# Performance work log

Measured on AMD Instinct MI355X. Metric: run time of the kernel, lower is better.

## Reference

```python
import math
import jax
import jax.numpy as jnp
from jax import lax
import numpy as np


D_MODEL = 2048
BATCH = 1
SEQ = 8192
DEPTH = 4

GRID_W = 64
CTX_LEN = 256
D_MIX = D_MODEL
NORM_EPS = 1e-6

D_A = D_MIX // 4
A_HEADS = 4
A_HEAD_DIM = D_A // A_HEADS
A_CHUNK = 128

D_B = D_MIX // 4
B_HEADS = 4
B_KEY_DIM = D_B // B_HEADS
B_VAL_DIM = D_B // B_HEADS
B_CHUNK = 64

D_C = D_MIX // 2
C_HEADS = 4
C_HEAD_DIM = D_C // C_HEADS // 2
C_VAL_DIM = 2 * C_HEAD_DIM
Q_BLOCK = 128
ROPE_THETA = 10000.0
ROPE_AXIS_DIM = C_HEAD_DIM // 2

D_IN = 3 * D_A + 5 * D_B + 4 * D_C


def rms_norm(x, w):
    xf = x.astype(jnp.float32)
    y = xf * lax.rsqrt(jnp.mean(xf * xf, axis=-1, keepdims=True) + NORM_EPS)
    return (y * w.astype(jnp.float32)).astype(x.dtype)


def layer_norm(x, w, b):
    xf = x.astype(jnp.float32)
    mu = jnp.mean(xf, axis=-1, keepdims=True)
    xc = xf - mu
    var = jnp.mean(xc * xc, axis=-1, keepdims=True)
    return (xc * lax.rsqrt(var + NORM_EPS) * w.astype(jnp.float32) + b.astype(jnp.float32)).astype(x.dtype)


def split_columns(p):
    sizes = (D_A, D_A, D_A, D_B, D_B, D_B, D_B, D_B, D_C, D_C, D_C, D_C)
    idx = np.cumsum(sizes)[:-1].tolist()
    return jnp.split(p, idx, axis=-1)


def axial_rope_tables(seq):
    rows = seq // GRID_W
    row_ids = jnp.repeat(jnp.arange(rows, dtype=jnp.float32), GRID_W)
    col_ids = jnp.tile(jnp.arange(GRID_W, dtype=jnp.float32), rows)
    inv = ROPE_THETA ** (-jnp.arange(0, ROPE_AXIS_DIM, 2, dtype=jnp.float32) / ROPE_AXIS_DIM)
    ang_r = row_ids[:, None] * inv[None, :]
    ang_c = col_ids[:, None] * inv[None, :]
    return (jnp.cos(ang_r), jnp.sin(ang_r), jnp.cos(ang_c), jnp.sin(ang_c))


def rope_rotate(x, cos, sin):
    x1, x2 = jnp.split(x.astype(jnp.float32), 2, axis=-1)
    cos = cos[:, None, None, :]
    sin = sin[:, None, None, :]
    return jnp.concatenate([x1 * cos - x2 * sin, x2 * cos + x1 * sin], axis=-1)


def rope_2d(x, tabs):
    cos_r, sin_r, cos_c, sin_c = tabs
    x_row, x_col = jnp.split(x, 2, axis=-1)
    y = jnp.concatenate([rope_rotate(x_row, cos_r, sin_r), rope_rotate(x_col, cos_c, sin_c)], axis=-1)
    return y.astype(x.dtype)


def gmlp_branch(u, v, z, ln_w, ln_b, ws, bs):
    bsz, t, _ = v.shape
    u = jax.nn.gelu(u, approximate=False)
    v = layer_norm(jax.nn.gelu(v, approximate=False), ln_w, ln_b)
    vr = v.reshape(bsz, t // A_CHUNK, A_CHUNK, A_HEADS, A_HEAD_DIM)
    s = jnp.einsum('hts,bnshd->bnthd', ws, vr) + bs.T[None, None, :, :, None]
    s = s.reshape(bsz, t, D_A)
    return u * s * jax.nn.silu(z)


def hgrn_heads(a):
    bsz, t, _ = a.shape
    return a.reshape(bsz, t, B_HEADS, a.shape[-1] // B_HEADS)


def hgrn_gates(a, lb):
    af = a.astype(jnp.float32)
    logf = jnp.logaddexp(jnp.log(lb), jnp.log1p(-lb) + jax.nn.log_sigmoid(af))
    k = (1.0 - lb) * jax.nn.sigmoid(-af)
    return hgrn_heads(k), hgrn_heads(logf)


def hgrn2_chunk_scan(q, k, v, logf, state0):
    bsz, t, h, _ = q.shape
    dv = v.shape[-1]
    n = t // B_CHUNK

    def to_chunks(a):
        return a.astype(jnp.float32).reshape(bsz, n, B_CHUNK, h, a.shape[-1]).transpose(1, 0, 2, 3, 4)

    lower = jnp.tril(jnp.ones((B_CHUNK, B_CHUNK), dtype=bool))[None, :, :, None, None]

    def step(state, inp):
        qc, kc, vc, gc = inp
        b = jnp.cumsum(gc, axis=1)
        o_inter = jnp.einsum('bthk,bhkv->bthv', qc * jnp.exp(b), state)
        decay = jnp.exp(jnp.where(lower, b[:, :, None] - b[:, None, :], -jnp.inf))
        scores = jnp.einsum('bthk,bshk,btshk->bths', qc, kc, decay)
        o_intra = jnp.einsum('bths,bshv->bthv', scores, vc)
        b_last = b[:, -1]
        k_dec = kc * jnp.exp(b_last[:, None] - b)
        new_state = jnp.exp(b_last)[..., None] * state + jnp.einsum('bshk,bshv->bhkv', k_dec, vc)
        return new_state, o_inter + o_intra

    final, out = lax.scan(step, state0, (to_chunks(q), to_chunks(k), to_chunks(v), to_chunks(logf)))
    out = out.transpose(1, 0, 2, 3, 4).reshape(bsz, t, h, dv)
    return final, out


def hgrn_output(o, z, norm_w):
    bsz, t = o.shape[0], o.shape[1]
    o = rms_norm(o.astype(z.dtype), norm_w).reshape(bsz, t, D_B)
    return o * jax.nn.silu(z)


def diff_attend(q, k, v, lam):
    s = jnp.einsum('bqhmd,bkhmd->bhmqk', q * (C_HEAD_DIM ** -0.5), k).astype(jnp.float32)
    p = jax.nn.softmax(s, axis=-1)
    w = p[:, :, 0] - lam * p[:, :, 1]
    return jnp.einsum('bhqk,bkhe->bqhe', w.astype(v.dtype), v)


def diff_output(o, z, subln_w, lam_init):
    bsz, t = o.shape[0], o.shape[1]
    o = (rms_norm(o, subln_w) * (1.0 - lam_init)).reshape(bsz, t, D_C)
    return o * jax.nn.silu(z)


def hybrid_layer(x, xc, c, c_ctx, ada_w, ada_b, norm_w, w_in, g_ln_w, g_ln_b, g_ws, g_bs,
                 lb_fwd, lb_bwd, h_norm_w, lam_params, lam_init, subln_w, w_out, rope, ctx_out):
    bsz, t, _ = x.shape
    shift, scale, gate = jnp.split(jax.nn.silu(c) @ ada_w + ada_b, 3, axis=-1)
    shift_c, scale_c, gate_c = jnp.split(jax.nn.silu(c_ctx) @ ada_w + ada_b, 3, axis=-1)
    h = rms_norm(x, norm_w) * (1.0 + scale[:, None]) + shift[:, None]
    hc = rms_norm(xc, norm_w) * (1.0 + scale_c) + shift_c

    (a_u, a_v, a_z, b_q, b_i, b_ff, b_fb, b_z, c_q, c_k, c_v, c_z) = split_columns(h @ w_in)
    (ac_u, ac_v, ac_z, bc_q, bc_i, bc_ff, bc_fb, bc_z, cc_q, cc_k, cc_v, cc_z) = split_columns(hc @ w_in)

    y_a = gmlp_branch(a_u, a_v, a_z, g_ln_w, g_ln_b, g_ws, g_bs)

    qx, vx = hgrn_heads(jax.nn.silu(b_q)), hgrn_heads(b_i)
    kfx, gfx = hgrn_gates(b_ff, lb_fwd)
    kbx, gbx = hgrn_gates(b_fb, lb_bwd)
    qcx, vcx = hgrn_heads(jax.nn.silu(bc_q)), hgrn_heads(bc_i)
    kfc, gfc = hgrn_gates(bc_ff, lb_fwd)
    kbc, gbc = hgrn_gates(bc_fb, lb_bwd)
    flip = lambda a: jnp.flip(a, axis=1)
    s0 = jnp.zeros((bsz, B_HEADS, B_KEY_DIM, B_VAL_DIM), jnp.float32)
    s_fwd, oc_f = hgrn2_chunk_scan(qcx, kfc, vcx, gfc, s0)
    _, ox_f = hgrn2_chunk_scan(qx, kfx, vx, gfx, s_fwd)
    s_bwd, oc_b = hgrn2_chunk_scan(flip(qcx), flip(kbc), flip(vcx), flip(gbc), s0)
    _, ox_b = hgrn2_chunk_scan(flip(qx), flip(kbx), flip(vx), flip(gbx), s_bwd)
    y_b = hgrn_output(ox_f + flip(ox_b), b_z, h_norm_w)

    lp = lam_params.astype(jnp.float32)
    lam = jnp.exp(jnp.sum(lp[0] * lp[1])) - jnp.exp(jnp.sum(lp[2] * lp[3])) + lam_init
    n_ctx = xc.shape[1]
    q_lat = rope_2d(c_q.reshape(bsz, t, C_HEADS, 2, C_HEAD_DIM), rope)
    k_lat = rope_2d(c_k.reshape(bsz, t, C_HEADS, 2, C_HEAD_DIM), rope)
    v_lat = c_v.reshape(bsz, t, C_HEADS, C_VAL_DIM)
    q_ctx = cc_q.reshape(bsz, n_ctx, C_HEADS, 2, C_HEAD_DIM)
    k_ctx = cc_k.reshape(bsz, n_ctx, C_HEADS, 2, C_HEAD_DIM)
    v_ctx = cc_v.reshape(bsz, n_ctx, C_HEADS, C_VAL_DIM)
    keys = jnp.concatenate([k_lat, k_ctx], axis=1)
    vals = jnp.concatenate([v_lat, v_ctx], axis=1)
    nb = t // Q_BLOCK
    q_blocks = q_lat.reshape(bsz, nb, Q_BLOCK, C_HEADS, 2, C_HEAD_DIM).transpose(1, 0, 2, 3, 4, 5)
    o_blocks = lax.map(lambda qb: diff_attend(qb, keys, vals, lam), q_blocks)
    o_lat = o_blocks.transpose(1, 0, 2, 3, 4).reshape(bsz, t, C_HEADS, C_VAL_DIM)
    y_c = diff_output(o_lat, c_z, subln_w, lam_init)

    y = jnp.concatenate([y_a, y_b, y_c], axis=-1) @ w_out
    x_new = x + gate[:, None] * y

    if ctx_out:
        yc_a = gmlp_branch(ac_u, ac_v, ac_z, g_ln_w, g_ln_b, g_ws, g_bs)
        yc_b = hgrn_output(oc_f + flip(oc_b), bc_z, h_norm_w)
        yc_c = diff_output(diff_attend(q_ctx, k_ctx, v_ctx, lam), cc_z, subln_w, lam_init)
        yc = jnp.concatenate([yc_a, yc_b, yc_c], axis=-1) @ w_out
        xc = xc + gate_c * yc
    return x_new, xc


def setup_inputs(seed: int = 0) -> dict:
    key = jax.random.key(seed)
    ks = jax.random.split(key, 20)
    f32 = jnp.float32

    def nrm(k, shape, s):
        return jax.random.normal(k, shape, f32) * s

    return {
        'x': nrm(ks[0], (BATCH, SEQ, D_MODEL), 1.0),
        'c': nrm(ks[1], (BATCH, D_MODEL), 1.0),
        'ctx': nrm(ks[2], (BATCH, CTX_LEN, D_MODEL), 1.0),
        'c_ctx': nrm(ks[3], (D_MODEL,), 1.0),
        'ada_w': nrm(ks[4], (DEPTH, D_MODEL, 3 * D_MODEL), 0.5 * D_MODEL ** -0.5),
        'ada_b': nrm(ks[5], (DEPTH, 3 * D_MODEL), 0.02),
        'norm_w': 1.0 + nrm(ks[6], (DEPTH, D_MODEL), 0.02),
        'w_in': nrm(ks[7], (DEPTH, D_MODEL, D_IN), D_MODEL ** -0.5),
        'gmlp_ln_w': 1.0 + nrm(ks[8], (DEPTH, D_A), 0.02),
        'gmlp_ln_b': nrm(ks[9], (DEPTH, D_A), 0.02),
        'gmlp_ws': nrm(ks[10], (DEPTH, A_HEADS, A_CHUNK, A_CHUNK), A_CHUNK ** -0.5),
        'gmlp_bs': 1.0 + nrm(ks[11], (DEPTH, A_HEADS, A_CHUNK), 0.02),
        'hgrn_lower_bounds': nrm(ks[12], (2, DEPTH, D_B), 0.1),
        'hgrn_norm_w': 1.0 + nrm(ks[13], (DEPTH, B_VAL_DIM), 0.02),
        'diff_lambda': nrm(ks[14], (DEPTH, 4, C_HEAD_DIM), 0.1),
        'diff_subln_w': 1.0 + nrm(ks[15], (DEPTH, C_VAL_DIM), 0.02),
        'w_out': nrm(ks[16], (DEPTH, D_MIX, D_MODEL), D_MIX ** -0.5),
        'final_norm_w': 1.0 + nrm(ks[17], (D_MODEL,), 0.02),
    }


def reference(x, c, ctx, c_ctx, ada_w, ada_b, norm_w, w_in, gmlp_ln_w, gmlp_ln_b, gmlp_ws, gmlp_bs,
              hgrn_lower_bounds, hgrn_norm_w, diff_lambda, diff_subln_w, w_out, final_norm_w):
    rope = axial_rope_tables(x.shape[1])
    lb_soft = jax.nn.softmax(hgrn_lower_bounds.astype(jnp.float32), axis=1)
    lb_cum = jnp.cumsum(lb_soft, axis=1)
    lb_all = lb_cum - lb_cum[:, :1]
    xc = ctx
    for layer in range(DEPTH):
        lam_init = 0.8 - 0.6 * math.exp(-0.3 * layer)
        x, xc = hybrid_layer(x, xc, c, c_ctx, ada_w[layer], ada_b[layer], norm_w[layer], w_in[layer],
                             gmlp_ln_w[layer], gmlp_ln_b[layer], gmlp_ws[layer], gmlp_bs[layer],
                             lb_all[0, layer], lb_all[1, layer], hgrn_norm_w[layer], diff_lambda[layer],
                             lam_init, diff_subln_w[layer], w_out[layer], rope, layer < DEPTH - 1)
    return rms_norm(x, final_norm_w)
```

## Files before the change

kernel.hip:

```cpp
#include <hip/hip_runtime.h>
#include <hip/hip_bf16.h>
#include <hip/hip_cooperative_groups.h>
#include <cstdio>
#include <cstdint>
namespace cg = cooperative_groups;
__device__ __forceinline__ int tidx() { int t = threadIdx.x; asm volatile("" : "+v"(t)); return t; }
#define LAS __attribute__((address_space(3)))
namespace pg8 {
#define PG8_LAS __attribute__((address_space(3)))
typedef unsigned short bf16_t;
typedef short bf16x8 __attribute__((ext_vector_type(8)));
typedef float f32x4 __attribute__((ext_vector_type(4)));
typedef unsigned u32x4 __attribute__((ext_vector_type(4)));
constexpr int BM = 256, BK = 64, HALF = 128, HTB = HALF * BK * 2  , STAGE_BYTES = 8 * HTB, NXCD = 8, WGM = 8;

__host__ __device__ __forceinline__ int lds_byte(int r, int c) { const int st = (r >> 4) * 2 + (c >> 5), rr = r & 15, cc = c & 31, ob = rr * 64 + cc * 2; return st * 1024 + (ob ^ (((ob >> 9) & 1) << 5)); }
__host__ __device__ __forceinline__ void stage_rc(int b, int& R, int& C) { const int st = b / 1024, sb = b % 1024, swz = sb ^ (((sb >> 9) & 1) << 5); R = (st >> 1) * 16 + swz / 64; C = (st & 1) * 32 + (swz % 64) / 2; }
__host__ __device__ __forceinline__ int perm32(int rho) { const int n = rho >> 4, i = rho & 15; return 8 * (i >> 2) + 4 * n + (i & 3); }

struct Unit { int pm, pn; };
struct Gemm { const bf16_t* A; const bf16_t* Bt; int M, N, K; };

struct StaticOrder {
    int nM, nN, nwg, G, c;
// ... 74 lines not shown
            for (int n = 0; n < 2; ++n) gv[bj][n] = *(const f32x4*)(g + col0 + bj * HALF + n * 16);
#pragma unroll
        for (int ai = 0; ai < 2; ++ai) { f32x4 xin[4][2][2];
#pragma unroll
            for (int m = 0; m < 4; ++m) { const float* rowi = Xin + (size_t)(row0 + ai * HALF + m * 16) * 2048 + col0;
#pragma unroll
                for (int bj = 0; bj < 2; ++bj)
#pragma unroll
                    for (int n = 0; n < 2; ++n) xin[m][bj][n] = *(const f32x4*)(rowi + bj * HALF + n * 16); }
            asm volatile("" ::: "memory");
#pragma unroll
            for (int m = 0; m < 4; ++m) { float* rowp = X + (size_t)(row0 + ai * HALF + m * 16) * 2048 + col0;
#pragma unroll
                for (int bj = 0; bj < 2; ++bj)
#pragma unroll
                    for (int n = 0; n < 2; ++n) *(f32x4*)(rowp + bj * HALF + n * 16) = xin[m][bj][n] + gv[bj][n] * acc[ai][bj][m][n]; }
            asm volatile("" ::: "memory"); }
    }
};
struct MainOrder : StaticOrder {
    __device__ bool next(int i, Unit& u) const {
        if (!StaticOrder::next(i, u)) return false;
        if (u.pn >= 28 && u.pm >= 29) { const int j = (31 - u.pm) * 4 + (u.pn - 28); u.pm = 32; u.pn = (j < 6) ? j : 8 + (j - 6); }
        return true;
    }
};
struct TailOrder {
    int t;
    __device__ bool next(int i, Unit& u) const {
        if (i != 0 || t >= 32) return false;
        if (t < 2) { u.pm = 32; u.pn = 6 + t; } else if (t < 20) { u.pm = 32; u.pn = 14 + (t - 2); } else { const int j = t - 20; u.pm = 31 - (j >> 2); u.pn = 28 + (j & 3); }
        return true;
    }
    __device__ __forceinline__ void a_ready(const Unit&) const {}
    __device__ __forceinline__ void done(const Unit&) const {}
};
template <class Epi, class Sched, bool ALIGN_EPI = false, bool SP2 = false>
__device__ __forceinline__ void gemm_phase(PG8_LAS unsigned char* lds, const Gemm g, const Sched& S, const Epi& E) {
    const int tid = tidx(), wid = __builtin_amdgcn_readfirstlane(tid >> 6), lane = tid & 63, wr = wid >> 2, wc = wid & 3, fr = lane & 15, fq = lane >> 4;
    const int K = g.K, nt = K / BK;
    unsigned voffA[2], voffB[2];
#pragma unroll
    for (int i = 0; i < 2; ++i) { int R, C; stage_rc(tid * 16 + i * 8192, R, C); const int Rb = Epi::PERM ? ((R & ~31) + perm32(R & 31)) : R;
        voffA[i] = (unsigned)(R * K + C) * 2u; voffB[i] = (unsigned)(Rb * K + C) * 2u; }
    const size_t kstep = (size_t)(BK * 2);
    const size_t hstep = (size_t)HALF * K * 2;
    const size_t tstep = 2 * hstep;
    const unsigned ldsw = (unsigned)wid * 1024u;
    const int aoff = lds_byte(wr * 64 + fr, fq * 8), boff = lds_byte(wc * 32 + fr, fq * 8);
#define PG8_SA(b, h) (((b) * 2 + (h)) * HTB)
#define PG8_SB(b, h) ((4 + (b) * 2 + (h)) * HTB)
#define PG8_STAGE(bufoff, gbase, voff) do { _Pragma("unroll") for (int _i = 0; _i < 2; ++_i) \
        __builtin_amdgcn_global_load_lds((const unsigned*)((const char*)(gbase) + (voff)[_i]), (PG8_LAS unsigned*)(lds + (bufoff) + ldsw + _i * 8192), 16, 0, 0); } while (0)
#define PG8_LDA(dst, b, h) do { _Pragma("unroll") for (int m = 0; m < 4; ++m) _Pragma("unroll") for (int k = 0; k < 2; ++k) dst[m][k] = *(const PG8_LAS bf16x8*)(lds + PG8_SA(b, h) + aoff + m * 2048 + k * 1024); } while (0)
#define PG8_LDB(dst, b, h) do { _Pragma("unroll") for (int n = 0; n < 2; ++n) _Pragma("unroll") for (int k = 0; k < 2; ++k) dst[n][k] = *(const PG8_LAS bf16x8*)(lds + PG8_SB(b, h) + boff + n * 2048 + k * 1024); } while (0)
#define PG8_MMA(ai, bj, At, Bt) do { __builtin_amdgcn_s_setprio(1); _Pragma("unroll") for (int m = 0; m < 4; ++m) _Pragma("unroll") for (int n = 0; n < 2; ++n) _Pragma("unroll") for (int k = 0; k < 2; ++k) \
        acc[ai][bj][m][n] = __builtin_amdgcn_mfma_f32_16x16x32_bf16(Bt[n][k], At[m][k], acc[ai][bj][m][n], 0, 0, 0); __builtin_amdgcn_s_setprio(0); } while (0)
#define PG8_WAIT_V(n) asm volatile("s_waitcnt vmcnt(" #n ")" ::: "memory")
#define PG8_WAIT_L(n) asm volatile("s_waitcnt lgkmcnt(" #n ")" ::: "memory")
#define PG8_BAR __builtin_amdgcn_s_barrier()
#define PG8_SCHED __builtin_amdgcn_sched_barrier(0)
    Unit cur, nxt; int ui = 0;
    if (!S.next(0, cur)) return;
    f32x4 acc[2][2][4][2];
#pragma unroll
    for (int a = 0; a < 2; ++a)
// ... 273 lines not shown
  bf16x8 kr0, kr1, vr0, vr1, vr2, vr3;
#define KLOAD(k0) do { kr0 = St::ld8(&Kh[(long)((k0) + sr) * LDK + sc]); kr1 = St::ld8(&Kh[(long)((k0) + 32 + sr) * LDK + sc]); } while (0)
#define VLOAD(k0) do { vr0 = St::ld8(&Vh[(long)((k0) + sr) * LDK + sc]); vr1 = St::ld8(&Vh[(long)((k0) + 32 + sr) * LDK + sc]); \
    vr2 = St::ld8(&Vh[(long)((k0) + sr) * LDK + 128 + sc]); vr3 = St::ld8(&Vh[(long)((k0) + 32 + sr) * LDK + 128 + sc]); } while (0)
#define KWRITE(b) do { *(bf16x8*)(K_lds + (b) * 16384 + KSWZ(sr, sc * 2)) = kr0; *(bf16x8*)(K_lds + (b) * 16384 + KSWZ(32 + sr, sc * 2)) = kr1; } while (0)
#define VWRITE(b) do { *(bf16x8*)(V_lds + ((b) * 2) * 16384 + vst0) = vr0; *(bf16x8*)(V_lds + ((b) * 2) * 16384 + vst1) = vr1; \
    *(bf16x8*)(V_lds + ((b) * 2 + 1) * 16384 + vst1) = vr2; *(bf16x8*)(V_lds + ((b) * 2 + 1) * 16384 + vst0) = vr3; } while (0)
#define QKH(P, b) do { P = f32x16{}; _Pragma("unroll") for (int d0 = 0; d0 < 8; ++d0) { const int cb = (d0 * 16 + hi * 8) * 2; \
    const bf16x8 kf = *reinterpret_cast<const bf16x8*>(K_lds + (b) * 16384 + KSWZ(32 * kh + r32, cb)); P = __builtin_amdgcn_mfma_f32_32x32x16_bf16(kf, qr[d0], P, 0, 0, 0); } } while (0)
#define PK4(P, BASE, OUT) do { unsigned a0 = cvtpk(P[BASE + 0], P[BASE + 1]), a1 = cvtpk(P[BASE + 2], P[BASE + 3]);   \
    unsigned b0 = cvtpk(P[BASE + 4], P[BASE + 5]), b1 = cvtpk(P[BASE + 6], P[BASE + 7]);                              \
    auto r0 = __builtin_amdgcn_permlane32_swap(a0, b0, false, false); auto r1 = __builtin_amdgcn_permlane32_swap(a1, b1, false, false); \
    u32x4 w = {r0[0], r1[0], r0[1], r1[1]}; OUT = *reinterpret_cast<bf16x8*>(&w); } while (0)
  const int NT = seq / KVBLK;
  f32x16 pc, pn; pn = f32x16{};
  bf16x8 q0 = {}, q1 = {}, q2 = {}, q3 = {};
  char* XC0 = XCH;
  KLOAD(0); VLOAD(0); asm volatile("s_waitcnt vmcnt(0)" ::: "memory"); KWRITE(0); VWRITE(0);
  KLOAD(KVBLK); VLOAD(KVBLK); asm volatile("s_waitcnt vmcnt(0)" ::: "memory"); KWRITE(1); VWRITE(1);
  __syncthreads();
  QKH(pc, 0);
  KLOAD((2 < NT ? 2 : NT - 1) * KVBLK);
  __syncthreads();
  for (int j = 0; j < NT; ++j) {
    const int b = j & 1;
    PvT T;
    pv2_issue<2, 3>(T, vb0 + (b ^ 1) * 32768);
    QKH(pn, b ^ 1);
    float ps = 0.f;
#pragma unroll
    for (int r = 0; r < 16; ++r) { pc[r] = __builtin_amdgcn_exp2f(fmaf(pc[r], C, mC)); ps += pc[r]; }
    l_reg += ps;
    pv2_mma(o[2], o[3], T, q0, q1, q2, q3);
    pv2_issue<0, 1>(T, vb0 + (b ^ 1) * 32768);
    bf16x8 own0, own1; PK4(pc, 0, own0); PK4(pc, 8, own1);
    *(bf16x8*)(XC0 + b * 16384 + ((wid * 2 + 0) * 64 + lane) * 16) = own0; *(bf16x8*)(XC0 + b * 16384 + ((wid * 2 + 1) * 64 + lane) * 16) = own1;
    KWRITE(b);
    pv2_mma(o[0], o[1], T, q0, q1, q2, q3);
    __syncthreads();
    VWRITE(b ^ 1);
    { const int kt = (j + 3 < NT) ? j + 3 : NT - 1, vt = (j + 2 < NT) ? j + 2 : NT - 1; KLOAD(kt * KVBLK); VLOAD(vt * KVBLK); }
    q0 = own0; q1 = own1;
    q2 = *(const bf16x8*)(XC0 + b * 16384 + (((wid ^ 4) * 2 + 0) * 64 + lane) * 16); q3 = *(const bf16x8*)(XC0 + b * 16384 + (((wid ^ 4) * 2 + 1) * 64 + lane) * 16);
    pc = pn;
  }
  { PvT T; const int vl = vb0 + ((NT - 1) & 1) * 32768;
    pv2_issue<2, 3>(T, vl); pv2_mma(o[2], o[3], T, q0, q1, q2, q3); pv2_issue<0, 1>(T, vl); pv2_mma(o[0], o[1], T, q0, q1, q2, q3); }
  l_reg += __shfl_xor(l_reg, 32);
  if (hi == 0) LI[kh * 128 + rg * 32 + r32] = l_reg;
  __syncthreads();
  float rli[16];
#pragma unroll
  for (int r = 0; r < 16; ++r) { const int row = rg * 32 + crow(r, hi); rli[r] = __builtin_amdgcn_rcpf(LI[row] + LI[128 + row]); }
  float* Ow = Ob + (long)(rg * 32) * LDO + kh * 128;
#pragma unroll
  for (int r = 0; r < 16; ++r) { const int orow = crow(r, hi);
    for (int d0 = 0; d0 < 4; ++d0) Ow[(long)orow * LDO + d0 * 32 + r32] = o[d0][r] * rli[r]; }
#undef KLOAD
#undef VLOAD
#undef KWRITE
#undef VWRITE
#undef QKH
#undef PK4
}
}
#define XB_TMO      128
#define XB_XCNT(j)  (256  + 64 * (j))
#define XB_XSUB(j)  (1280 + 64 * (j))
#define XB_XGEN(j)  (2304 + 64 * (j))
#define XB_TOP      3328
#define XB_TOPGEN   3392
#define XCD_BAR_WORDS 3456
#define XB_SPIN_CAP (1u << 18)

__device__ __forceinline__ unsigned xb_ld(unsigned* p)              { return __hip_atomic_load(p, __ATOMIC_RELAXED, __HIP_MEMORY_SCOPE_AGENT); }
__device__ __forceinline__ unsigned xb_add(unsigned* p, unsigned v) { return __hip_atomic_fetch_add(p, v, __ATOMIC_RELAXED, __HIP_MEMORY_SCOPE_AGENT); }
__device__ __forceinline__ unsigned xb_xcc_id() { return (unsigned)__builtin_amdgcn_s_getreg((3 << 11) | 20) & 0xFu; }
#define XB_SPIN(cond, bar) do { unsigned _sp = 0; while (cond) { __builtin_amdgcn_s_sleep(1); \
    if ((++_sp & 255u) == 0u) { if (xb_ld(&(bar)[XB_TMO])) break; if (_sp > XB_SPIN_CAP) { atomicAdd(&(bar)[XB_TMO], 1u); break; } } } } while (0)

// ... 29 lines not shown
        __builtin_amdgcn_s_waitcnt(0);
        unsigned nloc = b.st[0], nx = b.st[1];
        if (nloc == 0u) { xcd_barrier_complete(bar, b.x, nloc, nx); b.st[0] = nloc; b.st[1] = nx; }
        const unsigned old = xb_add(&bar[XB_XSUB(b.x)], 1u);
        const unsigned gen = old / nloc;
        if (old + 1u == (gen + 1u) * nloc) {
            __builtin_amdgcn_fence(__ATOMIC_RELEASE, "agent");
            asm volatile("s_waitcnt vmcnt(0)" ::: "memory");
            const unsigned og = xb_add(&bar[XB_TOP], 1u);
            const unsigned tg = og / nx;
            if (og + 1u == (tg + 1u) * nx) xb_add(&bar[XB_TOPGEN], 1u);
            else XB_SPIN(xb_ld(&bar[XB_TOPGEN]) == tg, bar);
            __builtin_amdgcn_fence(__ATOMIC_ACQUIRE, "agent");
            xb_add(&bar[XB_XGEN(b.x)], 1u);
            asm volatile("s_waitcnt vmcnt(0)" ::: "memory");
        } else {
            XB_SPIN(xb_ld(&bar[XB_XGEN(b.x)]) == gen, bar);
            __builtin_amdgcn_fence(__ATOMIC_ACQUIRE, "agent");
            asm volatile("s_waitcnt vmcnt(0)" ::: "memory");
        }
    }
    __syncthreads();
}

typedef unsigned short u16;
typedef short s8v __attribute__((ext_vector_type(8)));
typedef float f16v __attribute__((ext_vector_type(16)));
typedef float f4v __attribute__((ext_vector_type(4)));
typedef unsigned u2v __attribute__((ext_vector_type(2)));
constexpr int TL = 8192, TC = 256, TT = TL + TC, DM = 2048, DIN = 8192, PST = 8256;
constexpr int C_AU = 0, C_AV = 512, C_AZ = 1024, C_BQ = 1536, C_BI = 2048, C_BFF = 2560, C_BFB = 3072, C_BZ = 3584, C_CQ = 4096, C_CK = 5120, C_CV = 6144, C_CZ = 7168;
constexpr float EPS = 1e-6f;
constexpr int NCH = 132;
constexpr int CW_KMAX = XCD_BAR_WORDS, CW_SPLIT = CW_KMAX + 64, CTL_WORDS = CW_SPLIT + 4 * 17 * 64;
constexpr size_t WS_WIN = 0, WS_WOUT = WS_WIN + (size_t)4 * 8192 * 2048 * 2, WS_X = WS_WOUT + (size_t)4 * 2048 * 2048 * 2, WS_H = WS_X + (size_t)TT * DM * 4,
                 WS_P = WS_H + (size_t)TT * DM * 2, WS_Y = WS_P + (size_t)TT * PST * 2, WS_AO = WS_Y + (size_t)TT * DM * 2, WS_ST = WS_AO + (size_t)TT * DM * 4,
                 WS_DT = WS_ST + (size_t)2 * NCH * 4 * 16384 * 4, WS_MOD = WS_DT + (size_t)2 * NCH * 4 * 128 * 4, WS_LB = WS_MOD + (size_t)4 * 2 * 6144 * 4,
                 WS_LAM = WS_LB + (size_t)2 * 4 * 512 * 4, WS_CTL = WS_LAM + 256, WS_END = WS_CTL + (size_t)CTL_WORDS * 4;
constexpr int LDS_BYTES = 144 * 1024;
#ifndef PROBE_DUP
#define PROBE_DUP 0
#endif
struct Params { const float* in[18]; float* out; unsigned char* ws; };

__device__ __forceinline__ unsigned f2bf(float f) { unsigned u = __float_as_uint(f); return (u + 0x7fffu + ((u >> 16) & 1u)) >> 16; }
__device__ __forceinline__ unsigned pk2(float lo, float hi) { return f2bf(lo) | (f2bf(hi) << 16); }
__device__ __forceinline__ float bf2f(unsigned h) { return __uint_as_float(h << 16); }
__device__ __forceinline__ float bflo(unsigned w) { return __uint_as_float(w << 16); }
__device__ __forceinline__ float bfhi(unsigned w) { return __uint_as_float(w & 0xffff0000u); }
__device__ __forceinline__ float wave_sum(float v) {
#pragma unroll
    for (int o = 1; o < 64; o <<= 1) v += __shfl_xor(v, o);
    return v;
}
__device__ __forceinline__ int crow(int r, int hi) { return (r & 3) + 8 * (r >> 2) + 4 * hi; }
__device__ __forceinline__ float silu_f(float x) { return x * __builtin_amdgcn_rcpf(1.f + __expf(-x)); }
template <int K> __device__ __forceinline__ void mma32(f16v& acc, const LAS u16* A, int lda, const LAS u16* B, int ldb, int lane) {
    const LAS u16* a = A + (lane & 31) * lda + (lane >> 5) * 8; const LAS u16* b = B + (lane & 31) * ldb + (lane >> 5) * 8;
    s8v av[K / 16], bv[K / 16];
#pragma unroll
    for (int k = 0; k < K / 16; ++k) { av[k] = *(const LAS s8v*)(a + 16 * k); bv[k] = *(const LAS s8v*)(b + 16 * k); }
#pragma unroll
    for (int k = 0; k < K / 16; ++k) acc = __builtin_amdgcn_mfma_f32_32x32x16_bf16(av[k], bv[k], acc, 0, 0, 0);
}
template <int K> __device__ __forceinline__ void mma16(f4v& acc, const LAS u16* A, int lda, const LAS u16* B, int ldb, int lane) {
    const LAS u16* a = A + (lane & 15) * lda + (lane >> 4) * 8; const LAS u16* b = B + (lane & 15) * ldb + (lane >> 4) * 8;
    s8v av[K / 32], bv[K / 32];
// ... 275 lines not shown
    }
    LAS float* red = (LAS float*)L;
#pragma unroll
    for (int r = 0; r < 16; ++r) red[(w * 16 + r) * 64 + lane] = acc[r];
    __syncthreads();
    if (w < 2) { float xc[16], gc;
        gc = gate_c[n0 + (lane & 31)];
#pragma unroll
        for (int r = 0; r < 16; ++r) xc[r] = Xcin[(size_t)(r0 + 32 * w + crow(r, lane >> 5)) * DM + n0 + (lane & 31)];
        asm volatile("" ::: "memory");
#pragma unroll
        for (int r = 0; r < 16; ++r) { float s = 0.f;
#pragma unroll
            for (int q = 0; q < 4; ++q) s += red[((q * 2 + w) * 16 + r) * 64 + lane];
            const int row = TL + r0 + 32 * w + crow(r, lane >> 5), col = n0 + (lane & 31);
            X[(size_t)row * DM + col] = xc[r] + gc * s; } }
    __syncthreads();
}

__device__ __forceinline__ void split_arrive(unsigned* w  , unsigned xcc, unsigned nloc, int tid) {
    asm volatile("s_waitcnt vmcnt(0)" ::: "memory");
    __syncthreads();
    if (tid == 0) {
        const unsigned old = xb_add(&w[64 * xcc], 1u);
        if (old + 1u == nloc) { __builtin_amdgcn_fence(__ATOMIC_RELEASE, "agent"); asm volatile("s_waitcnt vmcnt(0)" ::: "memory"); (void)xb_add(&w[64 * 16], 1u); }
    }
}
__device__ __forceinline__ void split_wait(unsigned* w, unsigned nx, int tid) {
    if (tid == 0) { unsigned sp = 0; while (xb_ld(&w[64 * 16]) < nx) { __builtin_amdgcn_s_sleep(1); if (++sp > (1u << 22)) break; }
        __builtin_amdgcn_fence(__ATOMIC_ACQUIRE, "agent"); asm volatile("s_waitcnt vmcnt(0)" ::: "memory"); }
    __syncthreads();
}

__global__ void __launch_bounds__(512, 2) mega(Params p) {
    extern __shared__ __attribute__((aligned(16))) unsigned char lds[];
    cg::grid_group grid = cg::this_grid();
    LAS unsigned char* L = (LAS unsigned char*)lds;
    int tid = tidx(), lane = tid & 63, wave = tid >> 6; const int bid = blockIdx.x, G = gridDim.x;
    int gw = bid * 8 + wave; const int ngw = G * 8;
#define RETID() do { tid = tidx(); lane = tid & 63; wave = tid >> 6; gw = bid * 8 + wave; } while (0)
    unsigned char* ws = p.ws;
    volatile LAS unsigned* bst = (volatile LAS unsigned*)(L + LDS_BYTES - 16);
    if (tid < 4) bst[tid] = 0u;
    __syncthreads();
    XcdBarrier xbar = xcd_barrier_post((unsigned*)(ws + WS_CTL), bst);
#define GSYNC() xcd_barrier(xbar)
    u16* WIN = (u16*)(ws + WS_WIN); u16* WOUT = (u16*)(ws + WS_WOUT); float* X = (float*)(ws + WS_X); u16* H = (u16*)(ws + WS_H);
    u16* P = (u16*)(ws + WS_P); u16* Y = (u16*)(ws + WS_Y); float* AO = (float*)(ws + WS_AO); float* ST = (float*)(ws + WS_ST); float* DT = (float*)(ws + WS_DT);
    float* MOD = (float*)(ws + WS_MOD); float* LB = (float*)(ws + WS_LB); float* LAM = (float*)(ws + WS_LAM);

for (int rep_ = 0; rep_ < (PROBE_DUP == 7 ? 2 : 1); ++rep_) {
    { LAS float* scr = (LAS float*)(L + wave * 8448);
      for (int it = gw; it < 40960; it += ngw) {
          if (it < 32768) { const int l = it >> 13; transpose_item(p.in[7] + (size_t)l * 2048 * 8192, 2048, 8192, WIN + (size_t)l * 8192 * 2048, scr, it & 8191, lane, true); }
          else { const int r = it - 32768, l = r >> 11; transpose_item(p.in[16] + (size_t)l * 2048 * 2048, 2048, 2048, WOUT + (size_t)l * 2048 * 2048, scr, r & 2047, lane, false); } }
      __syncthreads();
      LAS float* red = (LAS float*)L;
      for (int it = bid; it < 768; it += G) { const int l = it / 192, col0 = (it % 192) * 32;
          const int c4 = tid & 7, kp = tid >> 3;
          const float* wp = p.in[4] + (size_t)l * 2048 * 6144 + col0 + c4 * 4;
          float4 a = {0.f, 0.f, 0.f, 0.f}, b = {0.f, 0.f, 0.f, 0.f};
#pragma unroll 16
          for (int kk = 0; kk < 32; ++kk) { const int k = 32 * kp + kk; const float sa = silu_f(p.in[1][k]), sb = silu_f(p.in[3][k]);
              const float4 wv = *(const float4*)(wp + (size_t)k * 6144);
              a.x += sa * wv.x; a.y += sa * wv.y; a.z += sa * wv.z; a.w += sa * wv.w; b.x += sb * wv.x; b.y += sb * wv.y; b.z += sb * wv.z; b.w += sb * wv.w; }
          LAS float* rp = red + (kp * 8 + c4) * 8;
          rp[0] = a.x; rp[1] = a.y; rp[2] = a.z; rp[3] = a.w; rp[4] = b.x; rp[5] = b.y; rp[6] = b.z; rp[7] = b.w;
          __syncthreads();
          if (tid < 64) { const int col = tid & 31, src = tid >> 5; float s = 0.f;
              for (int q = 0; q < 64; ++q) s += red[(q * 8 + (col >> 2)) * 8 + src * 4 + (col & 3)];
              MOD[((size_t)l * 2 + src) * 6144 + col0 + col] = s + p.in[5][(size_t)l * 6144 + col0 + col]; }
          __syncthreads(); }
      if (bid == G - 1) {
          for (int i = tid; i < 1024; i += 512) { const int d = i >> 9, c = i & 511; const float* lbp = p.in[12] + (size_t)d * 4 * 512 + c;
              const float v0 = lbp[0], v1 = lbp[512], v2 = lbp[1024], v3 = lbp[1536]; const float mx = fmaxf(fmaxf(v0, v1), fmaxf(v2, v3));
              const float e0 = __expf(v0 - mx), e1 = __expf(v1 - mx), e2 = __expf(v2 - mx), e3 = __expf(v3 - mx), inv = 1.f / (e0 + e1 + e2 + e3);
              float* o = LB + (size_t)d * 4 * 512 + c; o[0] = 0.f; o[512] = e1 * inv; o[1024] = (e1 + e2) * inv; o[1536] = (e1 + e2 + e3) * inv; }
          if (wave < 4) { const float* lp = p.in[14] + (size_t)wave * 4 * 128;
              const float s1 = wave_sum(lp[lane] * lp[128 + lane] + lp[64 + lane] * lp[128 + 64 + lane]);
              const float s2 = wave_sum(lp[256 + lane] * lp[384 + lane] + lp[256 + 64 + lane] * lp[384 + 64 + lane]);
              const float li = 0.8f - 0.6f * expf(-0.3f * (float)wave);
              if (lane == 0) { LAM[wave] = expf(s1) - expf(s2) + li; LAM[4 + wave] = li; } } }
    }
    grid.sync();

}

    if (PROBE_DUP == 8) { for (int q_ = 0; q_ < 20; ++q_) GSYNC(); }
    for (int l = 0; l < 4; ++l) {
        const float* mod = MOD + (size_t)l * 2 * 6144;
for (int rep_ = 0; rep_ < (PROBE_DUP == 1 ? 2 : 1); ++rep_) {
        RETID();
        { const float* nw = p.in[6] + (size_t)l * DM;
          for (int row = gw; row < TT; row += ngw) {
              const float4* xr = (const float4*)(l == 0 ? (row < TL ? p.in[0] + (size_t)row * DM : p.in[2] + (size_t)(row - TL) * DM) : X + (size_t)row * DM) + lane; float4 v[8]; float ss = 0.f;
#pragma unroll
              for (int j = 0; j < 8; ++j) { v[j] = xr[64 * j]; ss += v[j].x * v[j].x + v[j].y * v[j].y + v[j].z * v[j].z + v[j].w * v[j].w; }
              const float r = rsqrtf(wave_sum(ss) * (1.f / DM) + EPS);
              const float* md = mod + (row >= TL ? 6144 : 0);
              uint2* hp = (uint2*)(H + (size_t)row * DM) + lane;
#pragma unroll
              for (int j = 0; j < 8; ++j) { const int col = 4 * (lane + 64 * j); const float4 w4 = *(const float4*)(nw + col), sc = *(const float4*)(md + 2048 + col), sh = *(const float4*)(md + col);
                  uint2 o; o.x = pk2(v[j].x * r * w4.x * (1.f + sc.x) + sh.x, v[j].y * r * w4.y * (1.f + sc.y) + sh.y);
                  o.y = pk2(v[j].z * r * w4.z * (1.f + sc.z) + sh.z, v[j].w * r * w4.w * (1.f + sc.w) + sh.w); hp[64 * j] = o; } } }
        GSYNC();

}
        { pg8::Gemm g{H, WIN + (size_t)l * 8192 * 2048, TT, DIN, DM}; pg8::MainOrder S; S.init(TL, DIN, G, bid);
          pg8::EpiProj E{P};
          pg8::gemm_phase<pg8::EpiProj, pg8::MainOrder, true, true>(L, g, S, E); }
        RETID();
        { unsigned* sw_ = (unsigned*)(ws + WS_CTL) + CW_SPLIT + l * 17 * 64;
          split_arrive(sw_, xbar.x, bst[0], tid);
          if (bid < 32) { pg8::Gemm g{H, WIN + (size_t)l * 8192 * 2048, TT, DIN, DM}; pg8::TailOrder S{bid}; pg8::EpiProj E{P};
              pg8::gemm_phase<pg8::EpiProj, pg8::TailOrder, true, true>(L, g, S, E); }
          else { split_wait(sw_, bst[1], tid);
              const float* LB0 = LB + (size_t)l * 512; const float* LB1 = LB + (size_t)(4 + l) * 512;
              for (int it = bid - 32; it < 264 + 528; it += G - 32) { RETID();
                  if (it < 264) gmlp_item(P, p.in[8] + (size_t)l * 512, p.in[9] + (size_t)l * 512, p.in[10] + (size_t)l * 4 * 16384, p.in[11] + (size_t)l * 512, Y, it >> 2, it & 3, L, tid);
                  else { const int r = it - 264; hgrn_a_item(P, LB0, LB1, ST, DT, r >> 2, r & 3, L, tid); } } } }
        GSYNC();
        RETID();
        { float mx = 0.f;
// ... 29 lines not shown
                  if (it < 512 && G == 256) { const int rnd = it >> 8, wg = it & 255; item = ((wg & 7) << 6) | (rnd * 32 + (wg >> 3)); }
                  attn_item(P, AO, (const unsigned*)(ws + WS_CTL) + CW_KMAX + l * 8, item, (char*)lds); __syncthreads(); } }
              else { const int r = it - 528; hgrn_c_item(P, LB0, LB1, ST, p.in[13] + (size_t)l * 128, Y, r >> 2, r & 3, L, tid); } } }
        GSYNC();

}
for (int rep_ = 0; rep_ < (PROBE_DUP == 6 ? 2 : 1); ++rep_) {
        RETID();
        { const float lam = LAM[l], li1 = 1.f - LAM[4 + l]; const float* sw = p.in[15] + (size_t)l * 256;
          const int nrow = (l < 3) ? TT : TL;
          const bool side = (l < 3) && (G >= 32);
          const int apn = side ? (G - 16) * 8 : ngw;
          if (side && bid >= G - 16) { RETID(); const int r = 512 + (bid - (G - 16)); hgrn_c_item(P, LB + (size_t)l * 512, LB + (size_t)(4 + l) * 512, ST, p.in[13] + (size_t)l * 128, Y, r >> 2, r & 3, L, tid); }
          else
          { const float4 s4 = *(const float4*)(sw + lane * 4); const int vh = lane >> 5, e = (lane & 31) * 4, lim = nrow * 4;
            for (int it0 = gw; it0 < lim; it0 += 4 * apn) {
                float4 o0[4], o1[4]; uint2 zw[4];
#pragma unroll
                for (int q = 0; q < 4; ++q) { const int it = it0 + q * apn; const int itc = it < lim ? it : it0; const int row = itc >> 2, h = itc & 3;
                    o0[q] = *(const float4*)(AO + (size_t)row * DM + (h * 4 + vh) * 128 + e); o1[q] = *(const float4*)(AO + (size_t)row * DM + (h * 4 + 2 + vh) * 128 + e);
                    zw[q] = *(const uint2*)(P + (size_t)row * PST + C_CZ + h * 256 + lane * 4); }
                asm volatile("" ::: "memory");
#pragma unroll
                for (int q = 0; q < 4; ++q) { const int it = it0 + q * apn; const int row = it >> 2, h = it & 3;
                    const float d0 = o0[q].x - lam * o1[q].x, d1 = o0[q].y - lam * o1[q].y, d2 = o0[q].z - lam * o1[q].z, d3 = o0[q].w - lam * o1[q].w;
                    const float rs = rsqrtf(wave_sum(d0 * d0 + d1 * d1 + d2 * d2 + d3 * d3) * (1.f / 256.f) + EPS) * li1;
                    uint2 o; o.x = pk2(d0 * rs * s4.x * bflo(zw[q].x), d1 * rs * s4.y * bfhi(zw[q].x)); o.y = pk2(d2 * rs * s4.z * bflo(zw[q].y), d3 * rs * s4.w * bfhi(zw[q].y));
                    if (it < lim) *(uint2*)(Y + (size_t)row * DM + 1024 + h * 256 + lane * 4) = o; } } } }
        GSYNC();

}
        RETID();
        if (l < 3) { for (int rep_ = 0; rep_ < (PROBE_DUP == 9 ? 3 : 1); ++rep_) for (int tile = bid; tile < 256; tile += G) ctx_out_tile(Y, WOUT + (size_t)l * 2048 * 2048, l == 0 ? p.in[2] : X + (size_t)TL * DM, rep_ == 0 ? X : AO, mod + 6144 + 4096, tile, L, tid); }
        { const int M2 = TL;
          pg8::Gemm g{Y, WOUT + (size_t)l * 2048 * 2048, M2, DM, DM}; pg8::StaticOrder S; S.init(M2, DM, G, bid);
          pg8::EpiOut E{X, l == 0 ? p.in[0] : X, mod};
          pg8::gemm_phase<pg8::EpiOut, pg8::StaticOrder, true, true>(L, g, S, E); }
        GSYNC();
    }
    RETID();
    { const float* fw = p.in[17];
      for (int row = gw; row < TL; row += ngw) {
          const float4* xr = (const float4*)(X + (size_t)row * DM) + lane; float4 v[8]; float ss = 0.f;
#pragma unroll
          for (int j = 0; j < 8; ++j) { v[j] = xr[64 * j]; ss += v[j].x * v[j].x + v[j].y * v[j].y + v[j].z * v[j].z + v[j].w * v[j].w; }
          const float r = rsqrtf(wave_sum(ss) * (1.f / DM) + EPS);
          float4* op = (float4*)(p.out + (size_t)row * DM) + lane;
#pragma unroll
          for (int j = 0; j < 8; ++j) { const float4 w4 = *(const float4*)(fw + 4 * (lane + 64 * j)); op[64 * j] = make_float4(v[j].x * r * w4.x, v[j].y * r * w4.y, v[j].z * r * w4.z, v[j].w * r * w4.w); } } }
}

extern "C" void kernel_launch(void* const* d_in, const int* in_sizes, int n_in, void* d_out, int out_size, void* d_ws, size_t ws_size, hipStream_t stream) {
    static int grid = 0;
    if (grid == 0) {
        if (n_in != 18 || out_size != TL * DM || ws_size < WS_END) { fprintf(stderr, "kernel_launch: unexpected shapes (n_in %d out %d ws %zu need %zu)\n", n_in, out_size, ws_size, (size_t)WS_END); grid = -1; return; }
        int dev = 0, cus = 0, per_cu = 0;
        (void)hipGetDevice(&dev); (void)hipDeviceGetAttribute(&cus, hipDeviceAttributeMultiprocessorCount, dev);
        if (hipFuncSetAttribute((const void*)mega, hipFuncAttributeMaxDynamicSharedMemorySize, LDS_BYTES) != hipSuccess) { fprintf(stderr, "kernel_launch: hipFuncSetAttribute failed\n"); grid = -1; return; }
        (void)hipOccupancyMaxActiveBlocksPerMultiprocessor(&per_cu, (const void*)mega, 512, LDS_BYTES);
        if (per_cu < 1) per_cu = 1;
        grid = cus * per_cu;
        fprintf(stderr, "kernel_launch: grid %d (cus %d x %d)\n", grid, cus, per_cu);
    }
    if (grid < 0) return;
    if (hipMemsetAsync((char*)d_ws + WS_CTL, 0, (size_t)CTL_WORDS * 4, stream) != hipSuccess) { fprintf(stderr, "kernel_launch: memset failed\n"); return; }
    Params p{};
    for (int i = 0; i < 18; ++i) p.in[i] = (const float*)d_in[i];
    p.out = (float*)d_out; p.ws = (unsigned char*)d_ws;
    void* args[] = {&p};
    hipError_t e = hipLaunchCooperativeKernel((const void*)mega, dim3(grid), dim3(512), args, LDS_BYTES, stream);
    if (e != hipSuccess) fprintf(stderr, "kernel_launch: cooperative launch failed: %s (grid %d)\n", hipGetErrorString(e), grid);
}
```

Before: 4.535 ms.

## Fuse output GEMM with next-layer norm via per-panel counters; reschedule PV MMA

When the grid is exactly 256 blocks spread 32 per XCD across 8 XCDs, each block takes one fixed 256x256 output-projection panel. A per-row-panel arrival counter then lets the block run the next layer's adaLN RMSNorm, or the final norm, on its own rows without a separate grid-wide phase and barrier. The context-row norm uses a second split barrier. The attention inner loop also moves the second half of the PV issue and MMA to after the sync and Q-fragment exchange. This adds spin-waits and new control words, and the fused path only runs when the launch topology matches.

After: 4.479 ms. Within noise of the previous version (-1.3%).

```diff
diff --git a/kernel.hip b/kernel.hip
--- a/kernel.hip
+++ b/kernel.hip
@@ -130,6 +130,12 @@
         if (t < 2) { u.pm = 32; u.pn = 6 + t; } else if (t < 20) { u.pm = 32; u.pn = 14 + (t - 2); } else { const int j = t - 20; u.pm = 31 - (j >> 2); u.pn = 28 + (j & 3); }
         return true;
     }
+    __device__ __forceinline__ void a_ready(const Unit&) const {}
+    __device__ __forceinline__ void done(const Unit&) const {}
+};
+struct PanelOrder {
+    int pm, pn;
+    __device__ bool next(int i, Unit& u) const { if (i != 0) return false; u.pm = pm; u.pn = pn; return true; }
     __device__ __forceinline__ void a_ready(const Unit&) const {}
     __device__ __forceinline__ void done(const Unit&) const {}
 };
@@ -469,20 +475,19 @@
     for (int r = 0; r < 16; ++r) { pc[r] = __builtin_amdgcn_exp2f(fmaf(pc[r], C, mC)); ps += pc[r]; }
     l_reg += ps;
     pv2_mma(o[2], o[3], T, q0, q1, q2, q3);
-    pv2_issue<0, 1>(T, vb0 + (b ^ 1) * 32768);
     bf16x8 own0, own1; PK4(pc, 0, own0); PK4(pc, 8, own1);
     *(bf16x8*)(XC0 + b * 16384 + ((wid * 2 + 0) * 64 + lane) * 16) = own0; *(bf16x8*)(XC0 + b * 16384 + ((wid * 2 + 1) * 64 + lane) * 16) = own1;
     KWRITE(b);
-    pv2_mma(o[0], o[1], T, q0, q1, q2, q3);
     __syncthreads();
     VWRITE(b ^ 1);
     { const int kt = (j + 3 < NT) ? j + 3 : NT - 1, vt = (j + 2 < NT) ? j + 2 : NT - 1; KLOAD(kt * KVBLK); VLOAD(vt * KVBLK); }
     q0 = own0; q1 = own1;
     q2 = *(const bf16x8*)(XC0 + b * 16384 + (((wid ^ 4) * 2 + 0) * 64 + lane) * 16); q3 = *(const bf16x8*)(XC0 + b * 16384 + (((wid ^ 4) * 2 + 1) * 64 + lane) * 16);
+    pv2_issue<0, 1>(T, vb0 + b * 32768);
+    pv2_mma(o[0], o[1], T, q0, q1, q2, q3);
     pc = pn;
   }
-  { PvT T; const int vl = vb0 + ((NT - 1) & 1) * 32768;
-    pv2_issue<2, 3>(T, vl); pv2_mma(o[2], o[3], T, q0, q1, q2, q3); pv2_issue<0, 1>(T, vl); pv2_mma(o[0], o[1], T, q0, q1, q2, q3); }
+  { PvT T; pv2_issue<2, 3>(T, vb0 + ((NT - 1) & 1) * 32768); pv2_mma(o[2], o[3], T, q0, q1, q2, q3); }
   l_reg += __shfl_xor(l_reg, 32);
   if (hi == 0) LI[kh * 128 + rg * 32 + r32] = l_reg;
   __syncthreads();
@@ -578,7 +583,7 @@
 constexpr int C_AU = 0, C_AV = 512, C_AZ = 1024, C_BQ = 1536, C_BI = 2048, C_BFF = 2560, C_BFB = 3072, C_BZ = 3584, C_CQ = 4096, C_CK = 5120, C_CV = 6144, C_CZ = 7168;
 constexpr float EPS = 1e-6f;
 constexpr int NCH = 132;
-constexpr int CW_KMAX = XCD_BAR_WORDS, CW_SPLIT = CW_KMAX + 64, CTL_WORDS = CW_SPLIT + 4 * 17 * 64;
+constexpr int CW_KMAX = XCD_BAR_WORDS, CW_SPLIT = CW_KMAX + 64, CW_SPLIT2 = CW_SPLIT + 4 * 17 * 64, CW_TICK = CW_SPLIT2 + 4 * 17 * 64, CW_NCNT = CW_TICK + 16 * 64, CTL_WORDS = CW_NCNT + 4 * 32 * 64;
 constexpr size_t WS_WIN = 0, WS_WOUT = WS_WIN + (size_t)4 * 8192 * 2048 * 2, WS_X = WS_WOUT + (size_t)4 * 2048 * 2048 * 2, WS_H = WS_X + (size_t)TT * DM * 4,
                  WS_P = WS_H + (size_t)TT * DM * 2, WS_Y = WS_P + (size_t)TT * PST * 2, WS_AO = WS_Y + (size_t)TT * DM * 2, WS_ST = WS_AO + (size_t)TT * DM * 4,
                  WS_DT = WS_ST + (size_t)2 * NCH * 4 * 16384 * 4, WS_MOD = WS_DT + (size_t)2 * NCH * 4 * 128 * 4, WS_LB = WS_MOD + (size_t)4 * 2 * 6144 * 4,
@@ -920,6 +925,29 @@
     __syncthreads();
 }
 
+__device__ __forceinline__ void norm_rows(const float* X, const float* nw, const float* md, u16* H, int row0, int nrows, int wave, int lane) {
+    for (int row = row0 + wave; row < row0 + nrows; row += 8) {
+        const float4* xr = (const float4*)(X + (size_t)row * DM) + lane; float4 v[8]; float ss = 0.f;
+#pragma unroll
+        for (int j = 0; j < 8; ++j) { v[j] = xr[64 * j]; ss += v[j].x * v[j].x + v[j].y * v[j].y + v[j].z * v[j].z + v[j].w * v[j].w; }
+        const float r = rsqrtf(wave_sum(ss) * (1.f / DM) + EPS);
+        uint2* hp = (uint2*)(H + (size_t)row * DM) + lane;
+#pragma unroll
+        for (int j = 0; j < 8; ++j) { const int col = 4 * (lane + 64 * j); const float4 w4 = *(const float4*)(nw + col), sc = *(const float4*)(md + 2048 + col), sh = *(const float4*)(md + col);
+            uint2 o; o.x = pk2(v[j].x * r * w4.x * (1.f + sc.x) + sh.x, v[j].y * r * w4.y * (1.f + sc.y) + sh.y);
+            o.y = pk2(v[j].z * r * w4.z * (1.f + sc.z) + sh.z, v[j].w * r * w4.w * (1.f + sc.w) + sh.w); hp[64 * j] = o; } }
+}
+__device__ __forceinline__ void final_rows(const float* X, const float* fw, float* out, int row0, int nrows, int wave, int lane) {
+    for (int row = row0 + wave; row < row0 + nrows; row += 8) {
+        const float4* xr = (const float4*)(X + (size_t)row * DM) + lane; float4 v[8]; float ss = 0.f;
+#pragma unroll
+        for (int j = 0; j < 8; ++j) { v[j] = xr[64 * j]; ss += v[j].x * v[j].x + v[j].y * v[j].y + v[j].z * v[j].z + v[j].w * v[j].w; }
+        const float r = rsqrtf(wave_sum(ss) * (1.f / DM) + EPS);
+        float4* op = (float4*)(out + (size_t)row * DM) + lane;
+#pragma unroll
+        for (int j = 0; j < 8; ++j) { const float4 w4 = *(const float4*)(fw + 4 * (lane + 64 * j)); op[64 * j] = make_float4(v[j].x * r * w4.x, v[j].y * r * w4.y, v[j].z * r * w4.z, v[j].w * r * w4.w); } }
+}
+
 __global__ void __launch_bounds__(512, 2) mega(Params p) {
     extern __shared__ __attribute__((aligned(16))) unsigned char lds[];
     cg::grid_group grid = cg::this_grid();
@@ -932,6 +960,9 @@
     if (tid < 4) bst[tid] = 0u;
     __syncthreads();
     XcdBarrier xbar = xcd_barrier_post((unsigned*)(ws + WS_CTL), bst);
+    if (tid == 0) bst[2] = xb_add((unsigned*)(ws + WS_CTL) + CW_TICK + 64 * xbar.x, 1u);
+    __syncthreads();
+    const int myslot = (int)bst[2];
 #define GSYNC() xcd_barrier(xbar)
     u16* WIN = (u16*)(ws + WS_WIN); u16* WOUT = (u16*)(ws + WS_WOUT); float* X = (float*)(ws + WS_X); u16* H = (u16*)(ws + WS_H);
     u16* P = (u16*)(ws + WS_P); u16* Y = (u16*)(ws + WS_Y); float* AO = (float*)(ws + WS_AO); float* ST = (float*)(ws + WS_ST); float* DT = (float*)(ws + WS_DT);
@@ -972,11 +1003,17 @@
     }
     grid.sync();
 
-}
+
+}
+    bool fusedN = (G == 256);
+    { unsigned* bar_ = (unsigned*)(ws + WS_CTL); int nxc = 0;
+      for (int q_ = 0; q_ < 16; ++q_) { const unsigned c_ = xb_ld(&bar_[XB_XCNT(q_)]); if (c_) { ++nxc; if (c_ != 32u || q_ >= 8) fusedN = false; } }
+      if (nxc != 8) fusedN = false; }
 
     if (PROBE_DUP == 8) { for (int q_ = 0; q_ < 20; ++q_) GSYNC(); }
     for (int l = 0; l < 4; ++l) {
         const float* mod = MOD + (size_t)l * 2 * 6144;
+if (!fusedN || l == 0)
 for (int rep_ = 0; rep_ < (PROBE_DUP == 1 ? 2 : 1); ++rep_) {
         RETID();
         { const float* nw = p.in[6] + (size_t)l * DM;
@@ -1072,12 +1109,30 @@
 }
         RETID();
         if (l < 3) { for (int rep_ = 0; rep_ < (PROBE_DUP == 9 ? 3 : 1); ++rep_) for (int tile = bid; tile < 256; tile += G) ctx_out_tile(Y, WOUT + (size_t)l * 2048 * 2048, l == 0 ? p.in[2] : X + (size_t)TL * DM, rep_ == 0 ? X : AO, mod + 6144 + 4096, tile, L, tid); }
+        if (fusedN && l < 3) split_arrive((unsigned*)(ws + WS_CTL) + CW_SPLIT2 + l * 17 * 64, xbar.x, bst[0], tid);
+        if (fusedN) { const int pm = (int)xbar.x * 4 + (myslot >> 3), pn = myslot & 7;
+          pg8::Gemm g{Y, WOUT + (size_t)l * 2048 * 2048, TL, DM, DM}; pg8::PanelOrder S{pm, pn};
+          pg8::EpiOut E{X, l == 0 ? p.in[0] : X, mod};
+          pg8::gemm_phase<pg8::EpiOut, pg8::PanelOrder, true, true>(L, g, S, E);
+          RETID();
+          asm volatile("s_waitcnt vmcnt(0)" ::: "memory"); __syncthreads();
+          if (tid == 0) { unsigned* c_ = (unsigned*)(ws + WS_CTL) + CW_NCNT + 64 * (l * 32 + pm); (void)xb_add(c_, 1u); unsigned sp = 0;
+              while (xb_ld(c_) < 8u) { __builtin_amdgcn_s_sleep(1); if (++sp > (1u << 22)) break; }
+              __builtin_amdgcn_fence(__ATOMIC_ACQUIRE, "agent"); asm volatile("s_waitcnt vmcnt(0)" ::: "memory"); }
+          __syncthreads();
+          if (l < 3) { const float* mod1 = MOD + (size_t)(l + 1) * 2 * 6144; const float* nw1 = p.in[6] + (size_t)(l + 1) * DM;
+              norm_rows(X, nw1, mod1, H, pm * 256 + pn * 32, 32, wave, lane);
+              if (myslot < 4) { split_wait((unsigned*)(ws + WS_CTL) + CW_SPLIT2 + l * 17 * 64, bst[1], tid); RETID();
+                  norm_rows(X, nw1, mod1 + 6144, H, TL + ((int)xbar.x * 4 + myslot) * 8, 8, wave, lane); } }
+          else final_rows(X, p.in[17], p.out, pm * 256 + pn * 32, 32, wave, lane); }
+        else
         { const int M2 = TL;
           pg8::Gemm g{Y, WOUT + (size_t)l * 2048 * 2048, M2, DM, DM}; pg8::StaticOrder S; S.init(M2, DM, G, bid);
           pg8::EpiOut E{X, l == 0 ? p.in[0] : X, mod};
           pg8::gemm_phase<pg8::EpiOut, pg8::StaticOrder, true, true>(L, g, S, E); }
         GSYNC();
     }
+    if (!fusedN) {
     RETID();
     { const float* fw = p.in[17];
       for (int row = gw; row < TL; row += ngw) {
@@ -1088,6 +1143,7 @@
           float4* op = (float4*)(p.out + (size_t)row * DM) + lane;
 #pragma unroll
           for (int j = 0; j < 8; ++j) { const float4 w4 = *(const float4*)(fw + 4 * (lane + 64 * j)); op[64 * j] = make_float4(v[j].x * r * w4.x, v[j].y * r * w4.y, v[j].z * r * w4.z, v[j].w * r * w4.w); } } }
+}
 }
 
 extern "C" void kernel_launch(void* const* d_in, const int* in_sizes, int n_in, void* d_out, int out_size, void* d_ws, size_t ws_size, hipStream_t stream) {
```
